# Kernel tuning notes

Hardware: AMD Instinct MI355X
Metric: run time of the kernel (lower is better)

Reference implementation:

```python
"""Hybrid decoder layer stack (parallel head groups, Hymba-style integration).

Each layer computes:
  h = RMSNorm(x)
  z = h @ W_in                  single combined projection, columns = [pool | q | k | v]
  A = causal multi-scale pooling mixer on the pool columns (4 channel groups, windows 2/4/8/16)
  B = causal dilated sliding-window attention (8 heads, partial rotary), each head mixing the
      (window, dilation) branches (128,1), (512,4), (2048,16) by their softmax denominators
  x = x + concat(A, B) @ W_out
  x = x + CrossAttn(RMSNorm(x), RMSNorm(mem))            4 heads over 256 memory tokens
  x = x + PEER(RMSNorm(x))                               product-key single-neuron experts
and a final RMSNorm.

Inputs: x (BATCH, SEQ, D_MODEL) f32, mem (BATCH, 256, D_MODEL) f32, positions (BATCH, SEQ) int32,
per-layer parameters stacked on a leading DEPTH axis.
Output: (BATCH, SEQ, D_MODEL).
"""
import jax, jax.numpy as jnp
from jax import lax

D_MODEL = 2048
BATCH = 4
SEQ = 4096
DEPTH = 1

MEM_LEN = 256
POOL_WIDTH = 1024
POOL_WINDOWS = (2, 4, 8, 16)
POOL_GROUPS = len(POOL_WINDOWS)
POOL_GROUP = POOL_WIDTH // POOL_GROUPS
ATTN_HEADS = 8
HEAD_DIM = 128
ATTN_WIDTH = ATTN_HEADS * HEAD_DIM
MIX_WIDTH = POOL_WIDTH + ATTN_WIDTH
IN_COLS = POOL_WIDTH + 3 * ATTN_WIDTH
DILATED_PAIRS = ((128, 1), (512, 4), (2048, 16))
BLOCK = 128
ROPE_THETA = 500000.0
ROPE_DIM = HEAD_DIM // 4
CROSS_HEADS = 4
CROSS_HEAD_DIM = 128
CROSS_WIDTH = CROSS_HEADS * CROSS_HEAD_DIM
PEER_KEYS = 128
PEER_EXPERTS = PEER_KEYS * PEER_KEYS
PEER_HEADS = 8
PEER_QUERY_DIM = 256
PEER_HALF = PEER_QUERY_DIM // 2
PEER_TOPK = 16
PEER_TOKEN_BLOCK = 128
EPS = 1e-6


def rmsnorm(x, g):
    xf = x.astype(jnp.float32)
    y = xf * lax.rsqrt(jnp.mean(xf * xf, axis=-1, keepdims=True) + EPS)
    return (y * g.astype(jnp.float32)).astype(x.dtype)


def rope_partial(t, positions):
    half = ROPE_DIM // 2
    inv = ROPE_THETA ** (-jnp.arange(0, ROPE_DIM, 2, dtype=jnp.float32) / ROPE_DIM)
    ang = positions.astype(jnp.float32)[..., None] * inv
    cos = jnp.cos(ang)[:, :, None, :]
    sin = jnp.sin(ang)[:, :, None, :]
    tr = t[..., :ROPE_DIM].astype(jnp.float32)
    x1, x2 = tr[..., :half], tr[..., half:]
    rot = jnp.concatenate([x1 * cos - x2 * sin, x2 * cos + x1 * sin], axis=-1)
    return jnp.concatenate([rot.astype(t.dtype), t[..., ROPE_DIM:]], axis=-1)


def causal_pool_mixer(p, w_pool, pool_scale):
    B, S, _ = p.shape
    pg = p.reshape(B, S, POOL_GROUPS, POOL_GROUP)
    c = jnp.cumsum(pg.astype(jnp.float32), axis=1)
    t = jnp.arange(S)
    pooled = []
    for g, w in enumerate(POOL_WINDOWS):
        cg = c[:, :, g]
        prev = jnp.pad(cg, ((0, 0), (w, 0), (0, 0)))[:, :S]
        cnt = jnp.minimum(t + 1, w).astype(jnp.float32)[None, :, None]
        pooled.append((cg - prev) / cnt)
    mixed = (jnp.stack(pooled, axis=2) - pg.astype(jnp.float32)).astype(p.dtype)
    y = jnp.einsum('bsgc,gce->bsge', mixed, w_pool) * pool_scale
    return y.reshape(B, S, POOL_WIDTH)


def dilated_branch(q, k, v, window, dilation):
    B, S, H, Dh = q.shape
    L = S // dilation
    w_sub = window // dilation
    nb = -(-L // BLOCK)
    Lp = nb * BLOCK

    def to_sub(t):
        t = t.reshape(B, L, dilation, H, Dh).transpose(0, 2, 3, 1, 4).reshape(B * dilation, H, L, Dh)
        t = jnp.pad(t, ((0, 0), (0, 0), (0, Lp - L), (0, 0)))
        return t.reshape(B * dilation, H, nb, BLOCK, Dh)

    def with_prev(t):
        prev = jnp.pad(t, ((0, 0), (0, 0), (1, 0), (0, 0), (0, 0)))[:, :, :nb]
        return jnp.concatenate([prev, t], axis=3)

    qs = to_sub(q)
    kk = with_prev(to_sub(k))
    vv = with_prev(to_sub(v))
    s = jnp.einsum('ghnqd,ghnkd->ghnqk', qs, kk).astype(jnp.float32)
    ql = jnp.arange(BLOCK)[:, None]
    kl = jnp.arange(2 * BLOCK)[None, :]
    dist = ql + BLOCK - kl
    key_idx = jnp.arange(nb)[:, None, None] * BLOCK - BLOCK + kl[None]
    mask = (dist >= 0) & (dist <= w_sub) & (key_idx >= 0)
    s = jnp.where(mask, s, -jnp.inf)
    m = jnp.max(s, axis=-1, keepdims=True)
    pe = jnp.exp(s - m)
    l = jnp.sum(pe, axis=-1, keepdims=True)
    o = jnp.einsum('ghnqk,ghnkd->ghnqd', pe, vv.astype(jnp.float32)) / l
    lse = (m + jnp.log(l))[..., 0]
    o = o.reshape(B, dilation, H, Lp, Dh)[:, :, :, :L].transpose(0, 3, 1, 2, 4).reshape(B, S, H, Dh)
    lse = lse.reshape(B, dilation, H, Lp)[..., :L].transpose(0, 3, 1, 2).reshape(B, S, H)
    return o, lse


def dilated_attention(q, k, v):
    outs, lses = [], []
    for window, dilation in DILATED_PAIRS:
        o, lse = dilated_branch(q, k, v, window, dilation)
        outs.append(o)
        lses.append(lse)
    wts = jax.nn.softmax(jnp.stack(lses, axis=-1), axis=-1)
    o = sum(wts[..., i, None] * outs[i] for i in range(len(outs)))
    return o.astype(q.dtype)


def memory_cross_attention(h, memn, w_cq, w_ck, w_cv, w_co):
    B, S, _ = h.shape
    M = memn.shape[1]
    q = (h @ w_cq).reshape(B, S, CROSS_HEADS, CROSS_HEAD_DIM) * (CROSS_HEAD_DIM ** -0.5)
    k = (memn @ w_ck).reshape(B, M, CROSS_HEADS, CROSS_HEAD_DIM)
    v = (memn @ w_cv).reshape(B, M, CROSS_HEADS, CROSS_HEAD_DIM)
    s = jnp.einsum('bshd,bmhd->bhsm', q, k).astype(jnp.float32)
    p = jax.nn.softmax(s, axis=-1).astype(v.dtype)
    o = jnp.einsum('bhsm,bmhd->bshd', p, v).reshape(B, S, CROSS_WIDTH)
    return o @ w_co


def peer_ffn(h, w_pq, sub_keys_1, sub_keys_2, w_u, w_v):
    B, S, D = h.shape
    T = B * S
    hf = h.reshape(T, D)
    q = (hf @ w_pq).reshape(T, PEER_HEADS, 2, PEER_HALF)
    s1 = jnp.einsum('thd,kd->thk', q[:, :, 0], sub_keys_1).astype(jnp.float32)
    s2 = jnp.einsum('thd,kd->thk', q[:, :, 1], sub_keys_2).astype(jnp.float32)
    v1, i1 = lax.top_k(s1, PEER_TOPK)
    v2, i2 = lax.top_k(s2, PEER_TOPK)
    cand = (v1[..., :, None] + v2[..., None, :]).reshape(T, PEER_HEADS, PEER_TOPK * PEER_TOPK)
    sc, ci = lax.top_k(cand, PEER_TOPK)
    e1 = jnp.take_along_axis(i1, ci // PEER_TOPK, axis=-1)
    e2 = jnp.take_along_axis(i2, ci % PEER_TOPK, axis=-1)
    experts = e1 * PEER_KEYS + e2
    gates = jax.nn.softmax(sc, axis=-1).astype(h.dtype)
    nblk = T // PEER_TOKEN_BLOCK
    idx = experts.reshape(nblk, PEER_TOKEN_BLOCK, PEER_HEADS * PEER_TOPK)
    gts = gates.reshape(nblk, PEER_TOKEN_BLOCK, PEER_HEADS * PEER_TOPK)

    def expert_block(args):
        hb, ib, gb = args
        u = jnp.take(w_u, ib, axis=0)
        a = jnp.einsum('td,tkd->tk', hb, u)
        c = gb * jax.nn.gelu(a)
        vv = jnp.take(w_v, ib, axis=0)
        return jnp.einsum('tk,tkd->td', c, vv)

    y = lax.map(expert_block, (hf.reshape(nblk, PEER_TOKEN_BLOCK, D), idx, gts))
    return y.reshape(B, S, D)


def setup_inputs(seed: int = 0) -> dict:
    key = jax.random.key(seed)
    ks = jax.random.split(key, 24)
    f32 = jnp.float32

    def nrm(k, shape, scale):
        return jax.random.normal(k, shape, f32) * scale

    def gain(k, shape):
        return 1.0 + 0.02 * jax.random.normal(k, shape, f32)

    offset = jax.random.randint(ks[2], (BATCH, 1), 0, 1024, dtype=jnp.int32)
    positions = offset + jnp.arange(SEQ, dtype=jnp.int32)[None, :]
    return {
        "x": nrm(ks[0], (BATCH, SEQ, D_MODEL), 1.0),
        "mem": nrm(ks[1], (BATCH, MEM_LEN, D_MODEL), 1.0),
        "positions": positions,
        "g_mix": gain(ks[3], (DEPTH, D_MODEL)),
        "w_in": nrm(ks[4], (DEPTH, D_MODEL, IN_COLS), D_MODEL ** -0.5),
        "w_pool": nrm(ks[5], (DEPTH, POOL_GROUPS, POOL_GROUP, POOL_GROUP), POOL_GROUP ** -0.5),
        "pool_scale": 1.0 + 0.1 * jax.random.normal(ks[6], (DEPTH, POOL_GROUPS, POOL_GROUP), f32),
        "w_out": nrm(ks[7], (DEPTH, MIX_WIDTH, D_MODEL), MIX_WIDTH ** -0.5),
        "g_cross": gain(ks[8], (DEPTH, D_MODEL)),
        "g_mem": gain(ks[9], (DEPTH, D_MODEL)),
        "w_cq": nrm(ks[10], (DEPTH, D_MODEL, CROSS_WIDTH), D_MODEL ** -0.5),
        "w_ck": nrm(ks[11], (DEPTH, D_MODEL, CROSS_WIDTH), D_MODEL ** -0.5),
        "w_cv": nrm(ks[12], (DEPTH, D_MODEL, CROSS_WIDTH), D_MODEL ** -0.5),
        "w_co": nrm(ks[13], (DEPTH, CROSS_WIDTH, D_MODEL), CROSS_WIDTH ** -0.5),
        "g_ffn": gain(ks[14], (DEPTH, D_MODEL)),
        "w_pq": nrm(ks[15], (DEPTH, D_MODEL, PEER_HEADS * PEER_QUERY_DIM), D_MODEL ** -0.5),
        "sub_keys_1": nrm(ks[16], (DEPTH, PEER_KEYS, PEER_HALF), PEER_HALF ** -0.5),
        "sub_keys_2": nrm(ks[17], (DEPTH, PEER_KEYS, PEER_HALF), PEER_HALF ** -0.5),
        "w_u": nrm(ks[18], (DEPTH, PEER_EXPERTS, D_MODEL), D_MODEL ** -0.5),
        "w_v": nrm(ks[19], (DEPTH, PEER_EXPERTS, D_MODEL), (PEER_HEADS * PEER_TOPK) ** -0.5),
        "g_final": gain(ks[20], (D_MODEL,)),
    }


def reference(x, mem, positions, g_mix, w_in, w_pool, pool_scale, w_out, g_cross, g_mem,
              w_cq, w_ck, w_cv, w_co, g_ffn, w_pq, sub_keys_1, sub_keys_2, w_u, w_v, g_final):
    B, S, _ = x.shape
    for i in range(DEPTH):
        h = rmsnorm(x, g_mix[i])
        z = h @ w_in[i]
        p = z[..., :POOL_WIDTH]
        q = z[..., POOL_WIDTH:POOL_WIDTH + ATTN_WIDTH].reshape(B, S, ATTN_HEADS, HEAD_DIM)
        k = z[..., POOL_WIDTH + ATTN_WIDTH:POOL_WIDTH + 2 * ATTN_WIDTH].reshape(B, S, ATTN_HEADS, HEAD_DIM)
        v = z[..., POOL_WIDTH + 2 * ATTN_WIDTH:].reshape(B, S, ATTN_HEADS, HEAD_DIM)
        pool_out = causal_pool_mixer(p, w_pool[i], pool_scale[i])
        q = rope_partial(q, positions) * (HEAD_DIM ** -0.5)
        k = rope_partial(k, positions)
        attn_out = dilated_attention(q, k, v).reshape(B, S, ATTN_WIDTH)
        x = x + jnp.concatenate([pool_out, attn_out], axis=-1) @ w_out[i]
        memn = rmsnorm(mem, g_mem[i])
        x = x + memory_cross_attention(rmsnorm(x, g_cross[i]), memn, w_cq[i], w_ck[i], w_cv[i], w_co[i])
        x = x + peer_ffn(rmsnorm(x, g_ffn[i]), w_pq[i], sub_keys_1[i], sub_keys_2[i], w_u[i], w_v[i])
    return rmsnorm(x, g_final)
```

## Files before the change

kernel.hip:

```cpp
#include <hip/hip_runtime.h>
#include <hip/hip_cooperative_groups.h>
#include <stdint.h>
#include <stdio.h>
namespace cg = cooperative_groups;

#ifndef DUP_MASK
#define DUP_MASK 0
#endif
#ifndef MULTI_LAUNCH
#define MULTI_LAUNCH 0
#endif

#define DI __device__ __forceinline__
typedef unsigned short bfr;
using bf16x8 = __attribute__((ext_vector_type(8))) short;
using s16x4  = __attribute__((ext_vector_type(4))) short;
using f32x4  = __attribute__((ext_vector_type(4))) float;
using u32x4  = __attribute__((ext_vector_type(4))) unsigned;
using u32x2  = __attribute__((ext_vector_type(2))) unsigned;
using bf2    = __attribute__((ext_vector_type(2))) __bf16;
using f32x2  = __attribute__((ext_vector_type(2))) float;
using v6u    = __attribute__((ext_vector_type(6))) unsigned;
using v16f   = __attribute__((ext_vector_type(16))) float;
using v32f   = __attribute__((ext_vector_type(32))) float;
// ... 106 lines not shown
      const char* a3 = a2 + kstep; const char* b3 = b2 + kstep;
      G8_LDB(B0, 0, 0); G8_SCHED; G8_LDA(At, 0, 0); G8_STAGE(G8_SA(1, 1), a1 + hstepA, voffA);
      G8_WAIT_L(8); G8_BAR; G8_WAIT_L(0); G8_MMA(0, 0, At, B0); G8_BAR; G8_SCHED;
      G8_LDB(B1, 0, 1); G8_STAGE(G8_SB(0, 0), b2, voffB);
      G8_BAR; G8_WAIT_L(0); G8_MMA(0, 1, At, B1); G8_BAR;
      G8_LDA(At, 0, 1); G8_STAGE(G8_SA(0, 0), a2, voffA);
      G8_BAR; G8_WAIT_L(0); G8_MMA(1, 0, At, B0); G8_BAR; G8_SCHED;
      G8_STAGE(G8_SB(0, 1), b2 + hstepB, voffB);
      G8_WAIT_V(6); G8_BAR; G8_MMA(1, 1, At, B1); G8_BAR;
      G8_LDB(B0, 1, 0); G8_SCHED; G8_LDA(At, 1, 0); G8_STAGE(G8_SA(0, 1), a2 + hstepA, voffA);
      G8_WAIT_L(8); G8_BAR; G8_WAIT_L(0); G8_MMA(0, 0, At, B0); G8_BAR; G8_SCHED;
      G8_LDB(B1, 1, 1); G8_STAGE(G8_SB(1, 0), b3, voffB);
      G8_BAR; G8_WAIT_L(0); G8_MMA(0, 1, At, B1); G8_BAR;
      G8_LDA(At, 1, 1); G8_STAGE(G8_SA(1, 0), a3, voffA);
      G8_BAR; G8_WAIT_L(0); G8_MMA(1, 0, At, B0); G8_BAR; G8_SCHED;
      G8_STAGE(G8_SB(1, 1), b3 + hstepB, voffB);
      G8_WAIT_V(6); G8_BAR; G8_MMA(1, 1, At, B1); G8_BAR;
    }
    E(acc, cpm, cpn, wr, wc, fr, fq);
    if (!has_next) break;
#pragma unroll
    for (int a = 0; a < 2; ++a)
#pragma unroll
      for (int b = 0; b < 2; ++b)
#pragma unroll
        for (int m = 0; m < 4; ++m)
#pragma unroll
          for (int n = 0; n < 2; ++n) acc[a][b][m][n] = f32x4{0.f, 0.f, 0.f, 0.f};
    cpm = npm; cpn = npn; cA = nA; cB = nB; ++ui;
  }
  G8_WAIT_V(0);
  if (wr == 0) G8_BAR;
  G8_BAR;
#undef G8_SA
#undef G8_SB
#undef G8_STAGE
#undef G8_LDA
#undef G8_LDB
#undef G8_MMA
#undef G8_WAIT_V
#undef G8_WAIT_L
#undef G8_BAR
#undef G8_SCHED
}
#define G8_FOREACH8(acc, pm, pn, wr, wc, fr, fq, ai, bj, m, row, col) \
  _Pragma("unroll") for (int ai = 0; ai < 2; ++ai) _Pragma("unroll") for (int m = 0; m < 4; ++m) \
  _Pragma("unroll") for (int bj = 0; bj < 2; ++bj) \
    if (const int row = 256 * (pm) + 128 * ai + 64 * (wr) + 16 * m + (fr); true) if (const int col = 256 * (pn) + 128 * bj + 32 * (wc) + 8 * (fq); true)
DI u32x4 pack8(const f32x4 a, const f32x4 b, float sc) {
  return u32x4{pack2(a[0] * sc, a[1] * sc), pack2(a[2] * sc, a[3] * sc), pack2(b[0] * sc, b[1] * sc), pack2(b[2] * sc, b[3] * sc)};
}
typedef f32x4 Acc8[2][2][4][2];

template <bool BANDED, class RowF>
DI void attn_compute(const bf16x8 (&qf)[4], int q0, int key0, char* smem, RowF rowptr, float& m_out, float& l_out) {
  const int tid = threadIdx.x, lane = tid & 63, w = tid >> 6, fr = lane & 15, fq = lane >> 4;
  char* sK = smem;
  char* sV = smem + 65536;
  constexpr int NT = BANDED ? 10 : 16;
  const int t0 = BANDED ? (w & ~1) : 0;
  f32x4 s[NT];
#pragma unroll
  for (int j = 0; j < NT; ++j) {
    f32x4 a = f32x4{0.f, 0.f, 0.f, 0.f};
    const int key = (t0 + j) * 16 + fr;
#pragma unroll
    for (int kk = 0; kk < 4; ++kk) {
      const bf16x8 kf = *(const bf16x8*)(sK + key * 256 + (((kk * 4 + fq) ^ fr) << 4));
      a = mfma16(kf, qf[kk], a);
    }
    s[j] = a;
  }
  __syncthreads();
  const float L2E = 1.4426950408889634f;
  const float NINF = -__builtin_inff();
  float mx = NINF;
  const int lq = q0 + w * 16 + fr;
#pragma unroll
  for (int j = 0; j < NT; ++j)
#pragma unroll
    for (int i = 0; i < 4; ++i) {
      float v = s[j][i] * L2E;
      if (BANDED) {
        const int lk = key0 + (t0 + j) * 16 + fq * 4 + i;
        const int dist = lq - lk;
        const bool ok = (lk >= 0) && (dist >= 0) && (dist <= 128);
        v = ok ? v : NINF;
      }
      s[j][i] = v;
      mx = fmaxf(mx, v);
    }
  mx = fmaxf(mx, __shfl_xor(mx, 16));
  mx = fmaxf(mx, __shfl_xor(mx, 32));
  float l = 0.f;
#pragma unroll
  for (int j = 0; j < NT; ++j)
#pragma unroll
    for (int i = 0; i < 4; ++i) {
      const float p = __builtin_amdgcn_exp2f(s[j][i] - mx);
      s[j][i] = p;
      l += p;
    }
  l += __shfl_xor(l, 16);
  l += __shfl_xor(l, 32);
  bf16x8 pf[NT / 2];
#pragma unroll
  for (int c = 0; c < NT / 2; ++c) {
    u32x4 t;
    t[0] = pack2(s[2 * c][0], s[2 * c][1]);
    t[1] = pack2(s[2 * c][2], s[2 * c][3]);
    t[2] = pack2(s[2 * c + 1][0], s[2 * c + 1][1]);
    t[3] = pack2(s[2 * c + 1][2], s[2 * c + 1][3]);
    pf[c] = __builtin_bit_cast(bf16x8, t);
  }
  const int q4 = (lane & 15) >> 2, p4 = lane & 3;
  m_out = mx;
  l_out = l;
  char* stage = sK + w * 4224;
  const float il = 1.f / l;
#pragma unroll 2
  for (int dt = 0; dt < 8; ++dt) {
    f32x4 a = f32x4{0.f, 0.f, 0.f, 0.f};
#pragma unroll
    for (int c = 0; c < NT / 2; ++c) {
      const int kb = (t0 + 2 * c) * 16;
      const s16x4 lo = tr_read(sV + (kb + fq * 4 + q4) * 288 + (dt * 16 + p4 * 4) * 2);
// ... 249 lines not shown
      for (int ai = 0; ai < 2; ++ai)
#pragma unroll
        for (int m = 0; m < 4; ++m) {
          const int row = 256 * pm + 128 * ai + 64 * wr + 16 * m + fr;
          const int b = row >> 12, t = row & 4095;
          float sn[8], cs[8];
          if (rope) {
            const float4* tp = (const float4*)(p.ropetab + ((size_t)row * 16 + 8 * (fq & 1)) * 2);
#pragma unroll
            for (int e2 = 0; e2 < 4; ++e2) {
              const float4 t = tp[e2];
              cs[2 * e2] = t.x; sn[2 * e2] = t.y; cs[2 * e2 + 1] = t.z; sn[2 * e2 + 1] = t.w;
            }
          }
#pragma unroll
          for (int bj = 0; bj < 2; ++bj) {
            const int h = (pn & 3) * 2 + bj;
            f32x4 v0 = acc0[ai][bj][m][0], v1 = acc0[ai][bj][m][1];
            if (rope) {
#pragma unroll
              for (int i = 0; i < 4; ++i) {
                const float o0 = __shfl_xor(v0[i], 32), o1 = __shfl_xor(v1[i], 32);
                v0[i] = (fq < 2) ? v0[i] * cs[i] - o0 * sn[i] : v0[i] * cs[i] + o0 * sn[i];
                v1[i] = (fq < 2) ? v1[i] * cs[4 + i] - o1 * sn[4 + i] : v1[i] * cs[4 + i] + o1 * sn[4 + i];
              }
            }
            bfr* drow = dst + ((size_t)((b * 8 + h) * 4096 + t)) * 128 + 32 * wc + 8 * fq;
            *(u32x4*)(drow) = pack8(v0, v1, scale);
          }
        }
    }
  };
  gemm8((LAS unsigned char*)smem, p.hbuf, 2048, p.wInT, T_TOK, 4096, 2048, gridDim.x, blockIdx.x, epi);
}

DI void phase_mix_attn(const Params& p, char* smem) {
  const int tid = threadIdx.x, lane = tid & 63, w = tid >> 6, fr = lane & 15, fq = lane >> 4;
  {
    char* sK = smem;
    char* sV = smem + 65536;
    u32x4 kr[8], vr[8];
    bf16x8 qn[4];
    int pend_key0 = 0;
    auto decode = [&](int id, int& br, int& dl, int& bh, int& r, int& l0) {
      br = id >> 10;
      const int rem = id & 1023;
      dl = (br == 0) ? 1 : (br == 1 ? 4 : 16);
      const int nblk = 32 / dl;
      bh = rem >> 5;
      const int rn = rem & 31;
      r = rn / nblk;
      l0 = (rn % nblk) * 128;
    };
    auto issue = [&](int id) {
      int br, dl, bh, r, l0;
      decode(id, br, dl, bh, r, l0);
      const size_t base = (size_t)bh * 4096 * 128 + (size_t)r * 128;
      const bfr* Kb = p.kbuf + base;
      const bfr* Vb = p.vbuf + base;
      const int kvstride = dl * 128, key0 = l0 - 128;
#pragma unroll
      for (int i = 0; i < 8; ++i) {
        const int e = tid + i * 512, key = e >> 4, c = e & 15, lk = key0 + key;
        const int lkc = lk < 0 ? 0 : lk;
        const unsigned msk = lk < 0 ? 0u : 0xffffffffu;
        kr[i] = *(const u32x4*)(Kb + (long)lkc * kvstride + c * 8);
        vr[i] = *(const u32x4*)(Vb + (long)lkc * kvstride + c * 8);
        (void)msk;
      }
      pend_key0 = key0;
      const bfr* qrow = p.qbuf + base + (long)(l0 + w * 16 + fr) * kvstride;
#pragma unroll
      for (int kk = 0; kk < 4; ++kk) qn[kk] = *(const bf16x8*)(qrow + kk * 32 + fq * 8);
    };
    const bool remap = (gridDim.x == 256);
    const int nround = remap ? 12 : (3072 + (int)gridDim.x - 1) / (int)gridDim.x;
    auto item_of = [&](int k) -> int {
      if (!remap) return k * (int)gridDim.x + (int)blockIdx.x;
      const int xcd = blockIdx.x & 7, slot = blockIdx.x >> 3;
      const int bh = (k / 3) * 8 + xcd, br = k % 3;
      return (br * 32 + bh) * 32 + slot;
    };
    if (item_of(0) < 3072) issue(item_of(0));
    for (int k = 0; k < nround; ++k) {
      const int id = item_of(k);
      if (id >= 3072) break;
      __syncthreads();
#pragma unroll
      for (int i = 0; i < 8; ++i) {
        const int e = tid + i * 512, key = e >> 4, c = e & 15;
        const unsigned msk = (pend_key0 + key) < 0 ? 0u : 0xffffffffu;
        const u32x4 m4 = u32x4{msk, msk, msk, msk};
        *(u32x4*)(sK + key * 256 + ((c ^ (key & 15)) << 4)) = kr[i] & m4;
        *(u32x4*)(sV + key * 288 + c * 16) = vr[i] & m4;
      }
      bf16x8 qf[4];
#pragma unroll
      for (int kk = 0; kk < 4; ++kk) qf[kk] = qn[kk];
      __syncthreads();
      const int nid = (k + 1 < nround) ? item_of(k + 1) : 3072;
      if (nid < 3072) issue(nid);
      int br, dl, bh, r, l0;
      decode(id, br, dl, bh, r, l0);
      float mx, l;
      const int b = bh >> 3, h = bh & 7;
      const int tt = b * 4096 + (l0 + w * 16 + fr) * dl + r;
      bfr* obase = p.ob + (size_t)br * T_TOK * 1024 + h * 128;
      const int tq0 = b * 4096 + r, lw = l0 + w * 16;
      attn_compute<true>(qf, l0, l0 - 128, smem,
                         [&](int q) { return obase + (size_t)(tq0 + (lw + q) * dl) * 1024; }, mx, l);
      if (fq == 0) p.lse[(size_t)br * T_TOK * 8 + (size_t)tt * 8 + h] = mx + __builtin_amdgcn_logf(l);
    }
  }
  for (int id = 3072 + blockIdx.x; id < 3072 + 256; id += gridDim.x) {
    {
      const int ci = id - 3072;
      const int sub = tid >> 7, cgp = tid & 127;
      const int wdw = 2 << (cgp >> 5);
      const int t0 = ci * 64 + sub * 16, tin0 = t0 & 4095;
      const bfr* pb = p.pbuf + cgp * 8;
      float sum[8];
#pragma unroll
      for (int e = 0; e < 8; ++e) sum[e] = 0.f;
      for (int j = 1; j < wdw; ++j) {
        if (tin0 - j >= 0) {
          const u32x4 v = *(const u32x4*)(pb + (size_t)(t0 - j) * 1024);
#pragma unroll
          for (int e = 0; e < 4; ++e) { sum[2 * e] += bflo(v[e]); sum[2 * e + 1] += bfhi(v[e]); }
        }
      }
      for (int s = 0; s < 16; ++s) {
        const int t = t0 + s, tin = tin0 + s;
        const u32x4 v = *(const u32x4*)(pb + (size_t)t * 1024);
        float cur[8];
#pragma unroll
        for (int e = 0; e < 4; ++e) { cur[2 * e] = bflo(v[e]); cur[2 * e + 1] = bfhi(v[e]); }
        const float ic = 1.f / (float)min(tin + 1, wdw);
        u32x4 ov;
#pragma unroll
        for (int e = 0; e < 8; ++e) sum[e] += cur[e];
#pragma unroll
        for (int e = 0; e < 4; ++e) ov[e] = pack2(sum[2 * e] * ic - cur[2 * e], sum[2 * e + 1] * ic - cur[2 * e + 1]);
        *(u32x4*)(p.mixed + (size_t)t * 1024 + cgp * 8) = ov;
        if (tin - wdw + 1 >= 0) {
          const u32x4 u = *(const u32x4*)(pb + (size_t)(t - wdw + 1) * 1024);
#pragma unroll
          for (int e = 0; e < 4; ++e) { sum[2 * e] -= bflo(u[e]); sum[2 * e + 1] -= bfhi(u[e]); }
        }
      }
    }
  }
}

DI void phase_pool_combine(const Params& p, char* smem) {
  const int tid = threadIdx.x;
  {
    auto epi = [&](const Acc8& acc0, int pm, int pn, int wr, int wc, int fr, int fq) {
      G8_FOREACH8(acc0, pm, pn, wr, wc, fr, fq, ai, bj, m, row, col) {
        *(u32x4*)(p.hbuf + (size_t)row * 2048 + col) = pack8(acc0[ai][bj][m][0], acc0[ai][bj][m][1], 1.0f);
      }
    };
    gemm8((LAS unsigned char*)smem, p.mixed, 1024, p.wPoolT, T_TOK, 1024, 256, gridDim.x, blockIdx.x, epi, 512);
  }
// ... 49 lines not shown
        ss += __shfl_xor(ss, 32);
        if (fq == 0) atomicAdd(rowss + row, ss);
      }
  };
  gemm8((LAS unsigned char*)smem, A, lda, Bt, T_TOK, 2048, K, gridDim.x, blockIdx.x, epi);
}

DI void phase_gemm_pq(const Params& p, char* smem) {
  auto epi = [&](const Acc8& acc0, int pm, int pn, int wr, int wc, int fr, int fq) {
    G8_FOREACH8(acc0, pm, pn, wr, wc, fr, fq, ai, bj, m, row, col) {
      const float rs = rsqrtf(p.rowss2[row] * (1.f / 2048.f) + 1e-6f);
      *(u32x4*)(p.pq + (size_t)row * 2048 + col) = pack8(acc0[ai][bj][m][0], acc0[ai][bj][m][1], rs);
    }
  };
  gemm8((LAS unsigned char*)smem, p.hbuf, 2048, p.wPqT, T_TOK, 2048, 2048, gridDim.x, blockIdx.x, epi);
}
DI void phase_cross_proj(const Params& p, char* smem) {
  const int half = gridDim.x >> 1;
  if ((int)blockIdx.x < half) {
    auto epi = [&](const Acc8& acc0, int pm, int pn, int wr, int wc, int fr, int fq) {
      G8_FOREACH8(acc0, pm, pn, wr, wc, fr, fq, ai, bj, m, row, col) {
        const float scale = 0.08838834764831845f * rsqrtf(p.rowss1[row] * (1.f / 2048.f) + 1e-6f);
        *(u32x4*)(p.qc + (size_t)row * 512 + col) = pack8(acc0[ai][bj][m][0], acc0[ai][bj][m][1], scale);
      }
    };
    gemm8((LAS unsigned char*)smem, p.x2b, 2048, p.wCqT, T_TOK, 512, 2048, half, blockIdx.x, epi);
  } else if ((int)blockIdx.x < half + 16) {
    auto epi = [&](const Acc8& acc0, int pm, int pn, int wr, int wc, int fr, int fq) {
      G8_FOREACH8(acc0, pm, pn, wr, wc, fr, fq, ai, bj, m, row, col) {
        bfr* dst = (col < 512) ? p.kc : p.vc;
        const int cc = col & 511, hh = cc >> 7, d = cc & 127, bb = row >> 8, mm = row & 255;
        *(u32x4*)(dst + ((size_t)((bb * 4 + hh) * 256 + mm)) * 128 + d) = pack8(acc0[ai][bj][m][0], acc0[ai][bj][m][1], 1.0f);
      }
    };
    gemm8((LAS unsigned char*)smem, p.memn, 2048, p.wCkT, 1024, 1024, 2048, 16, blockIdx.x - half, epi);
  } else {
    const int nidle = gridDim.x - (half + 16);
    quant_rows_fp4<false>(p, (blockIdx.x - (half + 16)) * 8 + (threadIdx.x >> 6), nidle * 8, threadIdx.x & 63);
  }
}

DI void phase_cross_attn(const Params& p, char* smem) {
  const int tid = threadIdx.x, lane = tid & 63, w = tid >> 6, fr = lane & 15, fq = lane >> 4;
  for (int id = blockIdx.x; id < 512; id += gridDim.x) {
    const int b = id >> 7, h = (id >> 5) & 3, qt = id & 31;
    float mx, l;
    const size_t kvb = (size_t)(b * 4 + h) * 256 * 128;
    bfr* obase = p.oc + (size_t)(b * 4096 + qt * 128 + w * 16) * 512 + h * 128;
    attn_core<false>(p.qc + (size_t)b * 4096 * 512 + h * 128, 512, qt * 128, p.kc + kvb, p.vc + kvb, 128, 0, smem,
                     [&](int q) { return obase + (size_t)q * 512; }, mx, l);
  }
}

template <unsigned AMASK>
DI void route_cands(int (&top)[16], const float (&v1)[16], const float (&v2)[16]) {
#pragma unroll
  for (int a = 0; a < 16; ++a)
#pragma unroll
    for (int b = 0; b < 16; ++b)
      if (((AMASK >> a) & 1u) && (a + 1) * (b + 1) <= 16) topk_insert(top, (f2sort(v1[a] + v2[b]) & ~0xFF) | (a * 16 + b));
}
DI void bitonic_sort16_desc(int (&mg)[16]) {
#pragma unroll
  for (int st = 8; st >= 1; st >>= 1)
#pragma unroll
    for (int i = 0; i < 16; ++i)
      if ((i & st) == 0) { const int hi = max(mg[i], mg[i + st]), lo = min(mg[i], mg[i + st]); mg[i] = hi; mg[i + st] = lo; }
}
DI void phase_peer_route(const Params& p, char* smem) {
  const int tid = threadIdx.x, lane = tid & 63, w = tid >> 6, fr = lane & 15, fq = lane >> 4;
  char* sSK = smem;
  float* scores = (float*)(smem + 65536);
  int* lists = (int*)(smem + 65536 + 67584);
  int* tops = (int*)(smem + 65536);
  constexpr unsigned AM0 = (1u << 0) | (1u << 3) | (1u << 5) | (1u << 8) | (1u << 9) | (1u << 10) | (1u << 11);
  __syncthreads();
#pragma unroll
  for (int i = 0; i < 8; ++i) {
    const int id = tid + i * 512, key = id >> 4, c = id & 15;
    const bfr* src = (key < 128 ? p.sk1 : p.sk2) + (key & 127) * 128 + c * 8;
    *(u32x4*)(sSK + key * 256 + ((c ^ (key & 15)) << 4)) = *(const u32x4*)src;
  }
  for (int id = blockIdx.x; id < 2048; id += gridDim.x) {
    const int tt = id >> 3, h = id & 7;
    const int tok0 = tt * 64;
    __syncthreads();
    {
      const int tg = w & 3, hf = w >> 2;
      const bfr* arow = p.pq + (size_t)(tok0 + tg * 16 + fr) * 2048 + h * 256 + hf * 128;
      bf16x8 af[4];
#pragma unroll
      for (int kk = 0; kk < 4; ++kk) af[kk] = *(const bf16x8*)(arow + kk * 32 + fq * 8);
#pragma unroll
      for (int nt = 0; nt < 8; ++nt) {
        f32x4 a = f32x4{0.f, 0.f, 0.f, 0.f};
        const int key = hf * 128 + nt * 16 + fr;
#pragma unroll
        for (int kk = 0; kk < 4; ++kk) {
          const bf16x8 bfg = *(const bf16x8*)(sSK + key * 256 + (((kk * 4 + fq) ^ fr) << 4));
          a = mfma16(af[kk], bfg, a);
        }
#pragma unroll
        for (int i = 0; i < 4; ++i) scores[(hf * 64 + tg * 16 + fq * 4 + i) * 132 + nt * 16 + fr] = a[i];
      }
    }
    __syncthreads();
    {
      const int row = tid >> 2, part = tid & 3;
      int lst[16];
#pragma unroll
      for (int j = 0; j < 16; ++j) lst[j] = (int)0x80000000;
      const float* srow = scores + row * 132 + part * 32;
#pragma unroll 2
      for (int k4 = 0; k4 < 8; ++k4) {
        const float4 v = *(const float4*)(srow + k4 * 4);
        const int kb = part * 32 + k4 * 4;
        topk_insert(lst, (f2sort(v.x) & ~0x7F) | (kb + 0));
        topk_insert(lst, (f2sort(v.y) & ~0x7F) | (kb + 1));
        topk_insert(lst, (f2sort(v.z) & ~0x7F) | (kb + 2));
        topk_insert(lst, (f2sort(v.w) & ~0x7F) | (kb + 3));
      }
      int mg[16];
#pragma unroll
      for (int i = 0; i < 16; ++i) mg[i] = max(lst[i], __shfl_xor(lst[15 - i], 1));
      bitonic_sort16_desc(mg);
#pragma unroll
      for (int i = 0; i < 16; ++i) lst[i] = max(mg[i], __shfl_xor(mg[15 - i], 2));
      bitonic_sort16_desc(lst);
      if (part == 0) {
#pragma unroll
        for (int j4 = 0; j4 < 4; ++j4) {
          int4 t; t.x = lst[j4 * 4]; t.y = lst[j4 * 4 + 1]; t.z = lst[j4 * 4 + 2]; t.w = lst[j4 * 4 + 3];
          *(int4*)(lists + row * 16 + j4 * 4) = t;
        }
      }
    }
    __syncthreads();
    int top[16];
#pragma unroll
    for (int j = 0; j < 16; ++j) top[j] = (int)0x80000000;
    const int tokl = tid & 63;
    if (tid < 128) {
      float v1[16], v2[16];
#pragma unroll
      for (int j4 = 0; j4 < 4; ++j4) {
        const int4 t1 = *(const int4*)(lists + tokl * 16 + j4 * 4);
        const int4 t2 = *(const int4*)(lists + (64 + tokl) * 16 + j4 * 4);
        v1[j4 * 4] = sort2f(t1.x & ~0x7F); v1[j4 * 4 + 1] = sort2f(t1.y & ~0x7F); v1[j4 * 4 + 2] = sort2f(t1.z & ~0x7F); v1[j4 * 4 + 3] = sort2f(t1.w & ~0x7F);
        v2[j4 * 4] = sort2f(t2.x & ~0x7F); v2[j4 * 4 + 1] = sort2f(t2.y & ~0x7F); v2[j4 * 4 + 2] = sort2f(t2.z & ~0x7F); v2[j4 * 4 + 3] = sort2f(t2.w & ~0x7F);
      }
      if (tid < 64) {
        route_cands<AM0>(top, v1, v2);
      } else {
        route_cands<(~AM0) & 0xFFFFu>(top, v1, v2);
#pragma unroll
        for (int j4 = 0; j4 < 4; ++j4) {
          int4 t; t.x = top[j4 * 4]; t.y = top[j4 * 4 + 1]; t.z = top[j4 * 4 + 2]; t.w = top[j4 * 4 + 3];
          *(int4*)(tops + tokl * 16 + j4 * 4) = t;
        }
      }
    }
    __syncthreads();
    if (tid < 64) {
      int fin[16];
#pragma unroll
      for (int j4 = 0; j4 < 4; ++j4) {
        const int4 t = *(const int4*)(tops + tid * 16 + (3 - j4) * 4);
        fin[j4 * 4 + 0] = max(top[j4 * 4 + 0], t.w);
        fin[j4 * 4 + 1] = max(top[j4 * 4 + 1], t.z);
        fin[j4 * 4 + 2] = max(top[j4 * 4 + 2], t.y);
        fin[j4 * 4 + 3] = max(top[j4 * 4 + 3], t.x);
      }
      int ex[16];
      float val[16];
// ... 50 lines not shown
      a2 += __builtin_amdgcn_cvt_scalef32_pk_f32_fp4(uu, 1.0f, 1) * hp[c * 4 + 1];
      a2 += __builtin_amdgcn_cvt_scalef32_pk_f32_fp4(uu, 1.0f, 2) * hp[c * 4 + 2];
      a2 += __builtin_amdgcn_cvt_scalef32_pk_f32_fp4(uu, 1.0f, 3) * hp[c * 4 + 3];
    }
    part[k] = a2[0] + a2[1];
  }
  const bool up4 = (lane & 4) != 0, up2 = (lane & 2) != 0, up1 = (lane & 1) != 0;
  float q[4];
#pragma unroll
  for (int i = 0; i < 4; ++i) {
    const float keep = up4 ? part[i + 4] : part[i];
    const float send = up4 ? part[i] : part[i + 4];
    q[i] = keep + __shfl_xor(send, 4);
  }
  float r[2];
#pragma unroll
  for (int i = 0; i < 2; ++i) {
    const float keep = up2 ? q[i + 2] : q[i];
    const float send = up2 ? q[i] : q[i + 2];
    r[i] = keep + __shfl_xor(send, 2);
  }
  float v = (up1 ? r[1] : r[0]) + __shfl_xor(up1 ? r[0] : r[1], 1);
  v += __shfl_xor(v, 8);
  v += __shfl_xor(v, 16);
  v += __shfl_xor(v, 32);
  return v;
}
DI void peer_acc8(const u32x4 (&bufa)[8], f32x2 (&ys)[16], float cval, int g) {
#pragma unroll
  for (int k = 0; k < 8; ++k) {
    const float ck = __builtin_bit_cast(float, __builtin_amdgcn_readlane(__builtin_bit_cast(int, cval), g * 8 + k));
    const u32x4 u = bufa[k];
#pragma unroll
    for (int c = 0; c < 4; ++c) {
      const unsigned uu = u[c];
      ys[c * 4 + 0] += __builtin_amdgcn_cvt_scalef32_pk_f32_fp4(uu, 1.0f, 0) * ck;
      ys[c * 4 + 1] += __builtin_amdgcn_cvt_scalef32_pk_f32_fp4(uu, 1.0f, 1) * ck;
      ys[c * 4 + 2] += __builtin_amdgcn_cvt_scalef32_pk_f32_fp4(uu, 1.0f, 2) * ck;
      ys[c * 4 + 3] += __builtin_amdgcn_cvt_scalef32_pk_f32_fp4(uu, 1.0f, 3) * ck;
    }
  }
}

DI void phase_peer_expert(const Params& p) {
  const int lane = threadIdx.x & 63, wid = threadIdx.x >> 6;
  bool flag4;
  {
    float c1 = 1.0f, c2 = 2.0f;
    asm volatile("" : "+v"(c1), "+v"(c2));
    const unsigned w4 = __builtin_amdgcn_cvt_scalef32_pk_fp4_f32(0u, c1, c2, 1.0f, 0);
    const f32x2 r4 = __builtin_amdgcn_cvt_scalef32_pk_f32_fp4(w4, 1.0f, 0);
    flag4 = (r4[0] == 2.0f);
  }
  for (int tok = blockIdx.x * 8 + wid; tok < T_TOK; tok += gridDim.x * 8) {
    int myidx[2];
    float mygate[2];
    const float rs2 = rsqrtf(p.rowss2[tok] * (1.f / 2048.f) + 1e-6f);
#pragma unroll
    for (int half = 0; half < 2; ++half) {
      myidx[half] = p.idx[(size_t)tok * 128 + half * 64 + lane];
      mygate[half] = p.gates[(size_t)tok * 128 + half * 64 + lane];
    }
    u32x4 bufAa[8], bufBa[8];
    peer_load8u(bufAa, p.wU8, myidx[0], 0, lane);
    f32x2 hs[16];
    {
      float he[32];
#pragma unroll
      for (int j = 0; j < 2; ++j)
#pragma unroll
        for (int q = 0; q < 2; ++q) {
          const u32x4 t = *(const u32x4*)(p.hbuf + (size_t)tok * 2048 + j * 1024 + lane * 16 + q * 8);
#pragma unroll
          for (int c = 0; c < 4; ++c) { const unsigned tt = t[c]; he[j * 16 + q * 8 + c * 2] = bflo(tt); he[j * 16 + q * 8 + c * 2 + 1] = bfhi(tt); }
        }
#pragma unroll
      for (int i = 0; i < 16; ++i) {
        const float n0 = he[2 * i], n1 = he[2 * i + 1];
        hs[i] = f32x2{flag4 ? n1 : n0, flag4 ? n0 : n1};
      }
    }
    f32x2 ys[16];
#pragma unroll
    for (int e = 0; e < 16; ++e) ys[e] = f32x2{0.f, 0.f};
#pragma unroll 1
    for (int half = 0; half < 2; ++half) {
      const int idxv = half ? myidx[1] : myidx[0];
      const float gate = half ? mygate[1] : mygate[0];
      const float mysu = p.su[idxv], mysv = p.sv[idxv];
      float amine = 0.f;
#pragma unroll 1
      for (int g2 = 0; g2 < 3; ++g2) {
        peer_load8u(bufBa, p.wU8, idxv, 2 * g2 + 1, lane);
        SB();
        { const float v = peer_dot8(bufAa, hs, lane); if ((lane >> 3) == 2 * g2) amine = v; }
        SB();
        peer_load8u(bufAa, p.wU8, idxv, 2 * g2 + 2, lane);
        SB();
        { const float v = peer_dot8(bufBa, hs, lane); if ((lane >> 3) == 2 * g2 + 1) amine = v; }
        SB();
      }
      {
        peer_load8u(bufBa, p.wU8, idxv, 7, lane);
        SB();
        { const float v = peer_dot8(bufAa, hs, lane); if ((lane >> 3) == 6) amine = v; }
        SB();
        peer_load8u(bufAa, p.wV8, idxv, 0, lane);
        SB();
        { const float v = peer_dot8(bufBa, hs, lane); if ((lane >> 3) == 7) amine = v; }
        SB();
      }
      const float cval = gate * gelu_tanh(amine * mysu * rs2) * mysv;
      const int nidx = myidx[1];
#pragma unroll 1
      for (int g2 = 0; g2 < 3; ++g2) {
        peer_load8u(bufBa, p.wV8, idxv, 2 * g2 + 1, lane);
        SB();
        peer_acc8(bufAa, ys, cval, 2 * g2);
        SB();
        peer_load8u(bufAa, p.wV8, idxv, 2 * g2 + 2, lane);
        SB();
        peer_acc8(bufBa, ys, cval, 2 * g2 + 1);
        SB();
      }
      {
        peer_load8u(bufBa, p.wV8, idxv, 7, lane);
        SB();
        peer_acc8(bufAa, ys, cval, 6);
        SB();
        peer_load8u(bufAa, p.wU8, nidx, 0, lane);
        SB();
        peer_acc8(bufBa, ys, cval, 7);
        SB();
      }
    }
    float ss = 0.f;
#pragma unroll
    for (int i = 0; i < 16; ++i) { ys[i] += hs[i]; ss += ys[i][0] * ys[i][0] + ys[i][1] * ys[i][1]; }
    float ye[32];
#pragma unroll
    for (int i = 0; i < 16; ++i) {
      ye[2 * i] = flag4 ? ys[i][1] : ys[i][0];
      ye[2 * i + 1] = flag4 ? ys[i][0] : ys[i][1];
    }
    ss = wave_sum(ss);
    const float rs = rsqrtf(ss * (1.f / 2048.f) + 1e-6f);
#pragma unroll
    for (int j = 0; j < 2; ++j)
#pragma unroll
      for (int q = 0; q < 4; ++q) {
        const float4 gq = *(const float4*)(p.g_final + j * 1024 + lane * 16 + q * 4);
        const int b0 = j * 16 + q * 4;
        float4 o;
        o.x = ye[b0] * rs * gq.x; o.y = ye[b0 + 1] * rs * gq.y; o.z = ye[b0 + 2] * rs * gq.z; o.w = ye[b0 + 3] * rs * gq.w;
        *(float4*)(p.out + (size_t)tok * 2048 + j * 1024 + lane * 16 + q * 4) = o;
      }
  }
}

#define XB_TMO      128
#define XB_XCNT(j)  (256  + 64 * (j))
#define XB_XSUB(j)  (1280 + 64 * (j))
#define XB_XGEN(j)  (2304 + 64 * (j))
#define XB_TOP      3328
#define XB_TOPGEN   3392
#define XCD_BAR_WORDS 3456
#define XB_SPIN_CAP (1u << 20)
DI unsigned xb_ld(unsigned* p)              { return __hip_atomic_load(p, __ATOMIC_RELAXED, __HIP_MEMORY_SCOPE_AGENT); }
DI unsigned xb_add(unsigned* p, unsigned v) { return __hip_atomic_fetch_add(p, v, __ATOMIC_RELAXED, __HIP_MEMORY_SCOPE_AGENT); }
DI unsigned xb_xcc_id() { return (unsigned)__builtin_amdgcn_s_getreg((3 << 11) | 20) & 0xFu; }
#define XB_SPIN(cond, bar) do { unsigned _sp = 0; while (cond) { __builtin_amdgcn_s_sleep(1); \
    if ((++_sp & 255u) == 0u) { if (xb_ld(&(bar)[XB_TMO])) break; if (_sp > XB_SPIN_CAP) { atomicAdd(&(bar)[XB_TMO], 1u); break; } } } } while (0)
struct XcdBarrier { unsigned* bar; unsigned x; volatile LAS unsigned* st; };
DI XcdBarrier xcd_barrier_post(unsigned* bar, volatile LAS unsigned* st) {
  XcdBarrier b; b.bar = bar; b.x = xb_xcc_id(); b.st = st;
  if (threadIdx.x == 0) (void)xb_add(&bar[XB_XCNT(b.x)], 1u);
  return b;
}
DI void xcd_barrier_complete(unsigned* bar, unsigned x, unsigned& nloc, unsigned& nx) {
  const unsigned G = gridDim.x * gridDim.y * gridDim.z;
  unsigned sum, cnt, mine, sp = 0u;
  for (;;) {
    sum = 0u; cnt = 0u; mine = 0u;
#pragma unroll
    for (unsigned j = 0; j < 16; ++j) { const unsigned c = xb_ld(&bar[XB_XCNT(j)]); sum += c; cnt += (c > 0u) ? 1u : 0u; mine = (j == x) ? c : mine; }
    if (sum == G) break;
    __builtin_amdgcn_s_sleep(1);
    if ((++sp & 255u) == 0u) { if (xb_ld(&bar[XB_TMO])) break; if (sp > XB_SPIN_CAP) { atomicAdd(&bar[XB_TMO], 1u); break; } }
  }
  nloc = mine > 0u ? mine : 1u; nx = cnt > 0u ? cnt : 1u;
}
DI void xcd_barrier(const XcdBarrier& b) {
  asm volatile("s_waitcnt vmcnt(0)" ::: "memory");
  __syncthreads();
  if (threadIdx.x == 0) {
    unsigned* bar = b.bar;
    __builtin_amdgcn_s_waitcnt(0);
    unsigned nloc = b.st[0], nx = b.st[1];
    if (nloc == 0u) { xcd_barrier_complete(bar, b.x, nloc, nx); b.st[0] = nloc; b.st[1] = nx; }
    const unsigned old = xb_add(&bar[XB_XSUB(b.x)], 1u);
    const unsigned gen = old / nloc;
    if (old + 1u == (gen + 1u) * nloc) {
      __builtin_amdgcn_fence(__ATOMIC_RELEASE, "agent");
      asm volatile("s_waitcnt vmcnt(0)" ::: "memory");
      const unsigned og = xb_add(&bar[XB_TOP], 1u);
      const unsigned tg = og / nx;
      if (og + 1u == (tg + 1u) * nx) xb_add(&bar[XB_TOPGEN], 1u);
      else XB_SPIN(xb_ld(&bar[XB_TOPGEN]) == tg, bar);
      __builtin_amdgcn_fence(__ATOMIC_ACQUIRE, "agent");
// ... 91 lines not shown
```

Measured before the change: 1.658 ms.

## Split K/VQ prefetch in dilated attention, batch top-k sorts, prefetch next PEER token

The dilated-attention loop now prefetches the next item's K tile before compute and defers the V and Q prefetch until after the score MFMAs, via a mid-compute hook. This spreads register pressure and overlaps load latency with compute. The PEER routing replaces serial insertion-based top-k with bitonic sorts plus a merge of two 16-element lists. The PEER FFN loop prefetches the next token's indices, gates and first U weights across iterations. The changes raise live register counts and may reduce occupancy.

Result: faster. 1.611 ms (-2.9%).

```diff
diff --git a/kernel.hip b/kernel.hip
--- a/kernel.hip
+++ b/kernel.hip
@@ -182,8 +182,9 @@
 }
 typedef f32x4 Acc8[2][2][4][2];
 
-template <bool BANDED, class RowF>
-DI void attn_compute(const bf16x8 (&qf)[4], int q0, int key0, char* smem, RowF rowptr, float& m_out, float& l_out) {
+struct NoHook { DI void operator()() const {} };
+template <bool BANDED, class RowF, class MidF = NoHook>
+DI void attn_compute(const bf16x8 (&qf)[4], int q0, int key0, char* smem, RowF rowptr, float& m_out, float& l_out, MidF mid = MidF()) {
   const int tid = threadIdx.x, lane = tid & 63, w = tid >> 6, fr = lane & 15, fq = lane >> 4;
   char* sK = smem;
   char* sV = smem + 65536;
@@ -202,6 +203,7 @@
     s[j] = a;
   }
   __syncthreads();
+  mid();
   const float L2E = 1.4426950408889634f;
   const float NINF = -__builtin_inff();
   float mx = NINF;
@@ -557,23 +559,32 @@
       r = rn / nblk;
       l0 = (rn % nblk) * 128;
     };
-    auto issue = [&](int id) {
+    auto issueK = [&](int id) {
       int br, dl, bh, r, l0;
       decode(id, br, dl, bh, r, l0);
       const size_t base = (size_t)bh * 4096 * 128 + (size_t)r * 128;
       const bfr* Kb = p.kbuf + base;
-      const bfr* Vb = p.vbuf + base;
       const int kvstride = dl * 128, key0 = l0 - 128;
 #pragma unroll
       for (int i = 0; i < 8; ++i) {
         const int e = tid + i * 512, key = e >> 4, c = e & 15, lk = key0 + key;
         const int lkc = lk < 0 ? 0 : lk;
-        const unsigned msk = lk < 0 ? 0u : 0xffffffffu;
         kr[i] = *(const u32x4*)(Kb + (long)lkc * kvstride + c * 8);
+      }
+      pend_key0 = key0;
+    };
+    auto issueVQ = [&](int id) {
+      int br, dl, bh, r, l0;
+      decode(id, br, dl, bh, r, l0);
+      const size_t base = (size_t)bh * 4096 * 128 + (size_t)r * 128;
+      const bfr* Vb = p.vbuf + base;
+      const int kvstride = dl * 128, key0 = l0 - 128;
+#pragma unroll
+      for (int i = 0; i < 8; ++i) {
+        const int e = tid + i * 512, key = e >> 4, c = e & 15, lk = key0 + key;
+        const int lkc = lk < 0 ? 0 : lk;
         vr[i] = *(const u32x4*)(Vb + (long)lkc * kvstride + c * 8);
-        (void)msk;
-      }
-      pend_key0 = key0;
+      }
       const bfr* qrow = p.qbuf + base + (long)(l0 + w * 16 + fr) * kvstride;
 #pragma unroll
       for (int kk = 0; kk < 4; ++kk) qn[kk] = *(const bf16x8*)(qrow + kk * 32 + fq * 8);
@@ -586,7 +597,7 @@
       const int bh = (k / 3) * 8 + xcd, br = k % 3;
       return (br * 32 + bh) * 32 + slot;
     };
-    if (item_of(0) < 3072) issue(item_of(0));
+    if (item_of(0) < 3072) { issueK(item_of(0)); issueVQ(item_of(0)); }
     for (int k = 0; k < nround; ++k) {
       const int id = item_of(k);
       if (id >= 3072) break;
@@ -604,7 +615,7 @@
       for (int kk = 0; kk < 4; ++kk) qf[kk] = qn[kk];
       __syncthreads();
       const int nid = (k + 1 < nround) ? item_of(k + 1) : 3072;
-      if (nid < 3072) issue(nid);
+      if (nid < 3072) issueK(nid);
       int br, dl, bh, r, l0;
       decode(id, br, dl, bh, r, l0);
       float mx, l;
@@ -613,7 +624,8 @@
       bfr* obase = p.ob + (size_t)br * T_TOK * 1024 + h * 128;
       const int tq0 = b * 4096 + r, lw = l0 + w * 16;
       attn_compute<true>(qf, l0, l0 - 128, smem,
-                         [&](int q) { return obase + (size_t)(tq0 + (lw + q) * dl) * 1024; }, mx, l);
+                         [&](int q) { return obase + (size_t)(tq0 + (lw + q) * dl) * 1024; }, mx, l,
+                         [&]() { if (nid < 3072) issueVQ(nid); });
       if (fq == 0) p.lse[(size_t)br * T_TOK * 8 + (size_t)tt * 8 + h] = mx + __builtin_amdgcn_logf(l);
     }
   }
@@ -769,13 +781,26 @@
   }
 }
 
+DI void bitonic_sort16_desc(int (&mg)[16]);
+DI void top16_of_32(int (&a)[16], int (&b)[16]);
 template <unsigned AMASK>
 DI void route_cands(int (&top)[16], const float (&v1)[16], const float (&v2)[16]) {
+  int ca[16], cb[16];
+#pragma unroll
+  for (int j = 0; j < 16; ++j) { ca[j] = (int)0x80000000; cb[j] = (int)0x80000000; }
+  int c = 0;
 #pragma unroll
   for (int a = 0; a < 16; ++a)
 #pragma unroll
     for (int b = 0; b < 16; ++b)
-      if (((AMASK >> a) & 1u) && (a + 1) * (b + 1) <= 16) topk_insert(top, (f2sort(v1[a] + v2[b]) & ~0xFF) | (a * 16 + b));
+      if (((AMASK >> a) & 1u) && (a + 1) * (b + 1) <= 16) {
+        const int key = (f2sort(v1[a] + v2[b]) & ~0xFF) | (a * 16 + b);
+        if (c < 16) ca[c] = key; else cb[c - 16] = key;
+        ++c;
+      }
+  top16_of_32(ca, cb);
+#pragma unroll
+  for (int j = 0; j < 16; ++j) top[j] = ca[j];
 }
 DI void bitonic_sort16_desc(int (&mg)[16]) {
 #pragma unroll
@@ -783,6 +808,30 @@
 #pragma unroll
     for (int i = 0; i < 16; ++i)
       if ((i & st) == 0) { const int hi = max(mg[i], mg[i + st]), lo = min(mg[i], mg[i + st]); mg[i] = hi; mg[i + st] = lo; }
+}
+
+DI void sort16_desc(int (&x)[16]) {
+#pragma unroll
+  for (int k = 2; k <= 16; k <<= 1)
+#pragma unroll
+    for (int j = k >> 1; j > 0; j >>= 1)
+#pragma unroll
+      for (int i = 0; i < 16; ++i) {
+        const int l = i ^ j;
+        if (l > i) {
+          const int hi = max(x[i], x[l]), lo = min(x[i], x[l]);
+          const bool desc = ((i & k) == 0);
+          x[i] = desc ? hi : lo;
+          x[l] = desc ? lo : hi;
+        }
+      }
+}
+DI void top16_of_32(int (&a)[16], int (&b)[16]) {
+  sort16_desc(a);
+  sort16_desc(b);
+#pragma unroll
+  for (int i = 0; i < 16; ++i) a[i] = max(a[i], b[15 - i]);
+  bitonic_sort16_desc(a);
 }
 DI void phase_peer_route(const Params& p, char* smem) {
   const int tid = threadIdx.x, lane = tid & 63, w = tid >> 6, fr = lane & 15, fq = lane >> 4;
@@ -824,19 +873,23 @@
     __syncthreads();
     {
       const int row = tid >> 2, part = tid & 3;
-      int lst[16];
-#pragma unroll
-      for (int j = 0; j < 16; ++j) lst[j] = (int)0x80000000;
+      int lst[16], lsb[16];
       const float* srow = scores + row * 132 + part * 32;
-#pragma unroll 2
-      for (int k4 = 0; k4 < 8; ++k4) {
+#pragma unroll
+      for (int k4 = 0; k4 < 4; ++k4) {
         const float4 v = *(const float4*)(srow + k4 * 4);
+        const float4 u = *(const float4*)(srow + 16 + k4 * 4);
         const int kb = part * 32 + k4 * 4;
-        topk_insert(lst, (f2sort(v.x) & ~0x7F) | (kb + 0));
-        topk_insert(lst, (f2sort(v.y) & ~0x7F) | (kb + 1));
-        topk_insert(lst, (f2sort(v.z) & ~0x7F) | (kb + 2));
-        topk_insert(lst, (f2sort(v.w) & ~0x7F) | (kb + 3));
-      }
+        lst[k4 * 4 + 0] = (f2sort(v.x) & ~0x7F) | (kb + 0);
+        lst[k4 * 4 + 1] = (f2sort(v.y) & ~0x7F) | (kb + 1);
+        lst[k4 * 4 + 2] = (f2sort(v.z) & ~0x7F) | (kb + 2);
+        lst[k4 * 4 + 3] = (f2sort(v.w) & ~0x7F) | (kb + 3);
+        lsb[k4 * 4 + 0] = (f2sort(u.x) & ~0x7F) | (kb + 16);
+        lsb[k4 * 4 + 1] = (f2sort(u.y) & ~0x7F) | (kb + 17);
+        lsb[k4 * 4 + 2] = (f2sort(u.z) & ~0x7F) | (kb + 18);
+        lsb[k4 * 4 + 3] = (f2sort(u.w) & ~0x7F) | (kb + 19);
+      }
+      top16_of_32(lst, lsb);
       int mg[16];
 #pragma unroll
       for (int i = 0; i < 16; ++i) mg[i] = max(lst[i], __shfl_xor(lst[15 - i], 1));
@@ -993,17 +1046,31 @@
     const f32x2 r4 = __builtin_amdgcn_cvt_scalef32_pk_f32_fp4(w4, 1.0f, 0);
     flag4 = (r4[0] == 2.0f);
   }
-  for (int tok = blockIdx.x * 8 + wid; tok < T_TOK; tok += gridDim.x * 8) {
-    int myidx[2];
-    float mygate[2];
+  const int tstride = gridDim.x * 8;
+  int myidx[2] = {0, 0};
+  float mygate[2] = {0.f, 0.f};
+  u32x4 bufAa[8], bufBa[8];
+  {
+    const int tok0 = blockIdx.x * 8 + wid;
+    if (tok0 < T_TOK) {
+#pragma unroll
+      for (int half = 0; half < 2; ++half) {
+        myidx[half] = p.idx[(size_t)tok0 * 128 + half * 64 + lane];
+        mygate[half] = p.gates[(size_t)tok0 * 128 + half * 64 + lane];
+      }
+      peer_load8u(bufAa, p.wU8, myidx[0], 0, lane);
+    }
+  }
+  for (int tok = blockIdx.x * 8 + wid; tok < T_TOK; tok += tstride) {
+    const int ntok = (tok + tstride < T_TOK) ? tok + tstride : tok;
+    int nxidx[2];
+    float nxgate[2];
+#pragma unroll
+    for (int half = 0; half < 2; ++half) {
+      nxidx[half] = p.idx[(size_t)ntok * 128 + half * 64 + lane];
+      nxgate[half] = p.gates[(size_t)ntok * 128 + half * 64 + lane];
+    }
     const float rs2 = rsqrtf(p.rowss2[tok] * (1.f / 2048.f) + 1e-6f);
-#pragma unroll
-    for (int half = 0; half < 2; ++half) {
-      myidx[half] = p.idx[(size_t)tok * 128 + half * 64 + lane];
-      mygate[half] = p.gates[(size_t)tok * 128 + half * 64 + lane];
-    }
-    u32x4 bufAa[8], bufBa[8];
-    peer_load8u(bufAa, p.wU8, myidx[0], 0, lane);
     f32x2 hs[16];
     {
       float he[32];
@@ -1052,7 +1119,7 @@
         SB();
       }
       const float cval = gate * gelu_tanh(amine * mysu * rs2) * mysv;
-      const int nidx = myidx[1];
+      const int nidx = half ? nxidx[0] : myidx[1];
 #pragma unroll 1
       for (int g2 = 0; g2 < 3; ++g2) {
         peer_load8u(bufBa, p.wV8, idxv, 2 * g2 + 1, lane);
@@ -1096,6 +1163,7 @@
         o.x = ye[b0] * rs * gq.x; o.y = ye[b0 + 1] * rs * gq.y; o.z = ye[b0 + 2] * rs * gq.z; o.w = ye[b0 + 3] * rs * gq.w;
         *(float4*)(p.out + (size_t)tok * 2048 + j * 1024 + lane * 16 + q * 4) = o;
       }
+    myidx[0] = nxidx[0]; myidx[1] = nxidx[1]; mygate[0] = nxgate[0]; mygate[1] = nxgate[1];
   }
 }
 
```
